# Kernel tuning notes

Measured on AMD Instinct MI355X. Metric: run time of the kernel, lower is better.

The kernel has to match this reference:

```python
"""Two-layer hybrid bidirectional encoder trunk applied to two request groups with shared weights.

Layer 0: windowed grouped-query attention (|t-s| <= 128) with ALiBi distance penalty and a learned
per-head sink logit, in banded 128-query blocks. Layer 1: bidirectional gated linear attention
(GLA, chunked) with low-rank data-dependent forget gates, separate gates per direction.
Each mixer branch is widened Mamba-style: the combined input projection also yields a SiLU gate
of the branch width multiplying the branch output before the output projection. Post-norm with
DeepNorm residual scaling: x <- LayerNorm(alpha * x + mixer(x)).

Inputs : x_prompt (BATCH, SEQ, D_MODEL), x_sample (DEC_BATCH, DEC_SEQ, D_MODEL), weights.
Outputs: (y_prompt (BATCH, SEQ, D_MODEL), y_sample (DEC_BATCH, DEC_SEQ, D_MODEL)).
"""
import jax, jax.numpy as jnp
from jax import lax
import numpy as np

D_MODEL = 1024
BATCH = 8
SEQ = 4096
DEPTH = 2
DEC_BATCH = 16
DEC_SEQ = 4096

A_HEADS = 16
A_KV_HEADS = 4
A_HEAD_DIM = D_MODEL // A_HEADS
A_WIDTH = A_HEADS * A_HEAD_DIM
A_KV_WIDTH = A_KV_HEADS * A_HEAD_DIM
WINDOW = 128
BLOCK = 128
A_SPLITS = (A_WIDTH, A_KV_WIDTH, A_KV_WIDTH, A_WIDTH)

G_HEADS = 4
G_KEY_WIDTH = D_MODEL // 2
G_VAL_WIDTH = D_MODEL
G_KEY_DIM = G_KEY_WIDTH // G_HEADS
G_VAL_DIM = G_VAL_WIDTH // G_HEADS
G_GATE_RANK = 16
G_GATE_TAU = 16.0
G_CHUNK = 64
G_SPLITS = (G_KEY_WIDTH, G_KEY_WIDTH, G_VAL_WIDTH, G_VAL_WIDTH, G_GATE_RANK, G_GATE_RANK)

LN_EPS = 1e-5
RMS_EPS = 1e-6
DN_ALPHA = (2 * DEPTH) ** 0.25
DN_BETA = (8 * DEPTH) ** -0.25


def _split(h, sizes):
    idx = [int(i) for i in np.cumsum(sizes)[:-1]]
    return jnp.split(h, idx, axis=-1)


def layer_norm(x, g, b):
    xf = x.astype(jnp.float32)
    mu = jnp.mean(xf, axis=-1, keepdims=True)
    var = jnp.mean(jnp.square(xf - mu), axis=-1, keepdims=True)
    y = (xf - mu) * lax.rsqrt(var + LN_EPS) * g.astype(jnp.float32) + b.astype(jnp.float32)
    return y.astype(x.dtype)


def alibi_slopes(n_heads):
    return jnp.asarray(2.0 ** (-8.0 * np.arange(1, n_heads + 1) / n_heads), dtype=jnp.float32)


def window_attention(q, k, v, sink):
    B, S, H, dh = q.shape
    KV = k.shape[2]
    rep = H // KV
    nb = S // BLOCK
    qb = (q * dh ** -0.5).reshape(B, nb, BLOCK, KV, rep, dh)
    pad = ((0, 0), (BLOCK, BLOCK), (0, 0), (0, 0))
    kp = jnp.pad(k, pad).reshape(B, nb + 2, BLOCK, KV, dh)
    vp = jnp.pad(v, pad).reshape(B, nb + 2, BLOCK, KV, dh)
    kw = jnp.concatenate([kp[:, :-2], kp[:, 1:-1], kp[:, 2:]], axis=2)
    vw = jnp.concatenate([vp[:, :-2], vp[:, 1:-1], vp[:, 2:]], axis=2)
    qi = jnp.arange(BLOCK)[:, None] + BLOCK
    kj = jnp.arange(3 * BLOCK)[None, :]
    dist = jnp.abs(qi - kj).astype(jnp.float32)
    in_win = dist <= WINDOW
    kpos = (jnp.arange(nb)[:, None] - 1) * BLOCK + jnp.arange(3 * BLOCK)[None, :]
    kvalid = (kpos >= 0) & (kpos < S)
    slopes = alibi_slopes(H).reshape(KV, rep)
    bias = -slopes[:, :, None, None] * dist
    sink_l = sink.astype(jnp.float32).reshape(KV, rep)

    def one_block(args):
        qn, kn, vn, valid = args
        s = jnp.einsum('bqgrd,bkgd->bgrqk', qn, kn).astype(jnp.float32) + bias
        s = jnp.where(in_win & valid[None, :], s, -1e30)
        sk = jnp.broadcast_to(sink_l[None, :, :, None, None], s.shape[:-1] + (1,))
        p = jax.nn.softmax(jnp.concatenate([s, sk], axis=-1), axis=-1)[..., :-1]
        return jnp.einsum('bgrqk,bkgd->bqgrd', p.astype(vn.dtype), vn)

    out = lax.map(one_block, (jnp.moveaxis(qb, 1, 0), jnp.moveaxis(kw, 1, 0),
                              jnp.moveaxis(vw, 1, 0), kvalid))
    return jnp.moveaxis(out, 0, 1).reshape(B, S, H * dh)


def gla_direction(q, k, v, log_a, inclusive):
    B, S, H, dk = q.shape
    dv = v.shape[-1]
    nc = S // G_CHUNK

    def chunks(t):
        return jnp.moveaxis(t.reshape(B, nc, G_CHUNK, H, t.shape[-1]), 1, 0)

    qc, kc, vc = chunks(q), chunks(k), chunks(v)
    cum = jnp.cumsum(chunks(log_a.astype(jnp.float32)), axis=2)
    idx = jnp.arange(G_CHUNK)
    mask = (idx[:, None] >= idx[None, :]) if inclusive else (idx[:, None] > idx[None, :])

    def step(state, xs):
        qn, kn, vn, bn = xs
        qf, kf, vf = qn.astype(jnp.float32), kn.astype(jnp.float32), vn.astype(jnp.float32)
        b_last = bn[:, -1]
        q_dec = qf * jnp.exp(bn)
        k_inv = kf * jnp.exp(-bn)
        k_tail = kf * jnp.exp(b_last[:, None] - bn)
        inter = jnp.einsum('bthk,bhkv->bthv', q_dec, state)
        att = jnp.where(mask, jnp.einsum('bthk,bshk->bhts', q_dec, k_inv), 0.0)
        intra = jnp.einsum('bhts,bshv->bthv', att, vf)
        new_state = jnp.exp(b_last)[..., None] * state + jnp.einsum('bshk,bshv->bhkv', k_tail, vf)
        return new_state, inter + intra

    state0 = jnp.zeros((B, H, dk, dv), jnp.float32)
    _, out = lax.scan(step, state0, (qc, kc, vc, cum))
    return jnp.moveaxis(out, 0, 1).reshape(B, S, H, dv)


def attn_mixer(x, w_in, sink, w_out):
    B, S, _ = x.shape
    q, k, v, gate = _split(x @ w_in, A_SPLITS)
    o = window_attention(q.reshape(B, S, A_HEADS, A_HEAD_DIM),
                         k.reshape(B, S, A_KV_HEADS, A_HEAD_DIM),
                         v.reshape(B, S, A_KV_HEADS, A_HEAD_DIM), sink)
    return (o * jax.nn.silu(gate)) @ w_out


def gla_mixer(x, w_in, w_gate_f, b_gate_f, w_gate_b, b_gate_b, head_norm, w_out):
    B, S, _ = x.shape
    q, k, v, gate, lr_f, lr_b = _split(x @ w_in, G_SPLITS)
    q = q.reshape(B, S, G_HEADS, G_KEY_DIM) * G_KEY_DIM ** -0.5
    k = k.reshape(B, S, G_HEADS, G_KEY_DIM)
    v = v.reshape(B, S, G_HEADS, G_VAL_DIM)
    log_f = (jax.nn.log_sigmoid((lr_f @ w_gate_f + b_gate_f).astype(jnp.float32)) / G_GATE_TAU
             ).reshape(B, S, G_HEADS, G_KEY_DIM)
    log_b = (jax.nn.log_sigmoid((lr_b @ w_gate_b + b_gate_b).astype(jnp.float32)) / G_GATE_TAU
             ).reshape(B, S, G_HEADS, G_KEY_DIM)
    o_f = gla_direction(q, k, v, log_f, True)
    flip = lambda t: jnp.flip(t, axis=1)
    o_b = flip(gla_direction(flip(q), flip(k), flip(v), flip(log_b), False))
    of = o_f + o_b
    of = of * lax.rsqrt(jnp.mean(jnp.square(of), axis=-1, keepdims=True) + RMS_EPS)
    o = (of.reshape(B, S, G_VAL_WIDTH) * head_norm.astype(jnp.float32)).astype(x.dtype)
    return (o * jax.nn.silu(gate)) @ w_out


def setup_inputs(seed: int = 0) -> dict:
    key = jax.random.key(seed)
    ks = jax.random.split(key, 20)
    n = lambda k, shape, scale: jax.random.normal(k, shape, jnp.float32) * scale
    D = D_MODEL
    return {
        "x_prompt": n(ks[0], (BATCH, SEQ, D), 1.0),
        "x_sample": n(ks[1], (DEC_BATCH, DEC_SEQ, D), 1.0),
        "l0_w_in": n(ks[2], (D, sum(A_SPLITS)), D ** -0.5),
        "l0_sink": n(ks[3], (A_HEADS,), 0.5),
        "l0_w_out": n(ks[4], (A_WIDTH, D), A_WIDTH ** -0.5 * DN_BETA),
        "l0_ln_g": 1.0 + n(ks[5], (D,), 0.02),
        "l0_ln_b": n(ks[6], (D,), 0.02),
        "l1_w_in": n(ks[7], (D, sum(G_SPLITS)), D ** -0.5),
        "l1_w_gate_f": n(ks[8], (G_GATE_RANK, G_KEY_WIDTH), G_GATE_RANK ** -0.5),
        "l1_b_gate_f": n(ks[9], (G_KEY_WIDTH,), 0.1),
        "l1_w_gate_b": n(ks[10], (G_GATE_RANK, G_KEY_WIDTH), G_GATE_RANK ** -0.5),
        "l1_b_gate_b": n(ks[11], (G_KEY_WIDTH,), 0.1),
        "l1_head_norm": 1.0 + n(ks[12], (G_VAL_WIDTH,), 0.02),
        "l1_w_out": n(ks[13], (G_VAL_WIDTH, D), G_VAL_WIDTH ** -0.5 * DN_BETA),
        "l1_ln_g": 1.0 + n(ks[14], (D,), 0.02),
        "l1_ln_b": n(ks[15], (D,), 0.02),
    }


def reference(x_prompt, x_sample, l0_w_in, l0_sink, l0_w_out, l0_ln_g, l0_ln_b,
              l1_w_in, l1_w_gate_f, l1_b_gate_f, l1_w_gate_b, l1_b_gate_b, l1_head_norm,
              l1_w_out, l1_ln_g, l1_ln_b):
    mixers = (attn_mixer, gla_mixer)
    layer_params = (
        ((l0_w_in, l0_sink, l0_w_out), l0_ln_g, l0_ln_b),
        ((l1_w_in, l1_w_gate_f, l1_b_gate_f, l1_w_gate_b, l1_b_gate_b, l1_head_norm, l1_w_out),
         l1_ln_g, l1_ln_b),
    )

    def trunk(x):
        for i in range(DEPTH):
            p, g, b = layer_params[i]
            x = layer_norm(DN_ALPHA * x + mixers[i % len(mixers)](x, *p), g, b)
        return x

    y_prompt = trunk(x_prompt)
    y_sample = trunk(x_sample)
    return (y_prompt, y_sample)
```

## Files before the change

### kernel.hip

```cpp
#include <hip/hip_runtime.h>
#include <hip/hip_cooperative_groups.h>
#include <cstdio>
namespace cg = cooperative_groups;

typedef unsigned short bf16_t;
typedef short bf16x8 __attribute__((ext_vector_type(8)));
typedef short s16x4 __attribute__((ext_vector_type(4)));
typedef float f32x16 __attribute__((ext_vector_type(16)));
typedef float f32x4 __attribute__((ext_vector_type(4)));
typedef float f32x2 __attribute__((ext_vector_type(2)));
typedef unsigned u32x4 __attribute__((ext_vector_type(4)));
typedef unsigned u32x2 __attribute__((ext_vector_type(2)));
typedef __bf16 bfv2 __attribute__((ext_vector_type(2)));
#define DI __device__ __forceinline__
#define MFMA32(a, b, c) __builtin_amdgcn_mfma_f32_32x32x16_bf16((a), (b), (c), 0, 0, 0)

constexpr int T_TOK = 98304, TP = 32768, SEQ = 4096, NSEQ = 24, D = 1024;
constexpr int NTHR = 512;
constexpr size_t MiB = 1048576;
constexpr size_t RB = 192 * MiB;
constexpr int LDS_BYTES = 147456;
constexpr float LOG2E = 1.4426950408889634f;
constexpr float DN_ALPHA = 1.4142135623730951f;

struct Params {
    const float *xp, *xs, *w0in, *sink, *w0out, *ln0g, *ln0b, *w1in, *wgf, *bgf, *wgb, *bgb, *hnorm, *w1out, *ln1g, *ln1b;
    float* out;
    unsigned char* ws;
};

DI unsigned pk2(float a, float b) { f32x2 v = {a, b}; bfv2 r = __builtin_convertvector(v, bfv2); return __builtin_bit_cast(unsigned, r); }
DI float bf_lo(unsigned u) { return __uint_as_float(u << 16); }
DI float bf_hi(unsigned u) { return __uint_as_float(u & 0xffff0000u); }
DI float bf2f(bf16_t v) { return __uint_as_float(((unsigned)v) << 16); }
DI bf16_t f2bf(float a) { return (bf16_t)(pk2(a, 0.f) & 0xffffu); }
DI bf16x8 pack8(const f32x16& x, int s) {
    u32x4 p = {pk2(x[8 * s], x[8 * s + 1]), pk2(x[8 * s + 2], x[8 * s + 3]), pk2(x[8 * s + 4], x[8 * s + 5]), pk2(x[8 * s + 6], x[8 * s + 7])};
    return __builtin_bit_cast(bf16x8, p);
}
DI bf16x8 cat44(s16x4 lo, s16x4 hi) { return __builtin_shufflevector(lo, hi, 0, 1, 2, 3, 4, 5, 6, 7); }
DI int opq_tid() { int t = threadIdx.x; asm volatile("" : "+v"(t)); return t; }
DI float silu(float x) { return x / (1.0f + __expf(-x)); }
DI const float* xrow(const Params& p, int t) { return t < TP ? p.xp + (size_t)t * D : p.xs + (size_t)(t - TP) * D; }

constexpr size_t WS_WT0IN = 0, WS_WT0OUT = WS_WT0IN + 2560 * 1024 * 2, WS_WT1IN = WS_WT0OUT + 1024 * 1024 * 2, WS_WT1OUT = WS_WT1IN + 3104 * 1024 * 2;
constexpr size_t WS_A0 = 16 * MiB, WS_A1 = WS_A0 + RB, WS_A2 = WS_A1 + RB, WS_A3 = WS_A2 + RB, WS_A4 = WS_A3 + RB, WS_A5 = WS_A4 + RB;
constexpr size_t WS_K0 = WS_A3, WS_V0T = WS_A3 + 48 * MiB;
constexpr size_t WS_ELF = WS_A5, WS_ELB = WS_A5 + 1536 * 512 * 4;

DI void phase_convert(const Params& p, unsigned char* smem) {
    bf16_t* xb = (bf16_t*)(p.ws + WS_A0);
    const int tid = opq_tid();
    const size_t n8 = (size_t)T_TOK * D / 8;
    for (size_t i = (size_t)blockIdx.x * NTHR + tid; i < n8; i += (size_t)gridDim.x * NTHR) {
        const size_t e = i * 8; const int t = (int)(e >> 10);
        const float* src = xrow(p, t) + (e & 1023);
        const f32x4 a = *(const f32x4*)src, b = *(const f32x4*)(src + 4);
        u32x4 o = {pk2(a[0], a[1]), pk2(a[2], a[3]), pk2(b[0], b[1]), pk2(b[2], b[3])};
        *(u32x4*)(xb + e) = o;
    }
    float* tile = (float*)smem;
    for (int u = blockIdx.x; u < 3856; u += gridDim.x) {
        int v = u; const float* W; bf16_t* Wt; int N;
        if (v < 1280) { W = p.w0in; Wt = (bf16_t*)(p.ws + WS_WT0IN); N = 2560; }
        else if ((v -= 1280) < 512) { W = p.w0out; Wt = (bf16_t*)(p.ws + WS_WT0OUT); N = 1024; }
        else if ((v -= 512) < 1552) { W = p.w1in; Wt = (bf16_t*)(p.ws + WS_WT1IN); N = 3104; }
        else { v -= 1552; W = p.w1out; Wt = (bf16_t*)(p.ws + WS_WT1OUT); N = 1024; }
        const int nn32 = N / 32, nt = v % nn32, kt = v / nn32;
#pragma unroll
        for (int q = 0; q < 4; ++q) { const int e = tid + NTHR * q, kk = e >> 5, nn = e & 31; tile[kk * 33 + nn] = W[(size_t)(kt * 64 + kk) * N + nt * 32 + nn]; }
        __syncthreads();
#pragma unroll
        for (int q = 0; q < 2; ++q) { const int e = tid + NTHR * q, nn = e >> 5, kp = e & 31;
            *(unsigned*)(Wt + (size_t)(nt * 32 + nn) * 1024 + kt * 64 + 2 * kp) = pk2(tile[(2 * kp) * 33 + nn], tile[(2 * kp + 1) * 33 + nn]); }
        __syncthreads();
    }
}

DI void gemm_kloop(const bf16_t* __restrict__ P, const bf16_t* __restrict__ Q, unsigned char* smem, f32x16 (&acc)[4][2], int tid) {
    const int lane = tid & 63, wid = tid >> 6, wi = wid >> 2, wj = wid & 3, r = lane & 31, h = lane >> 5;
    const int crow = tid >> 3, ccol = (tid & 7) * 8;
#pragma unroll
    for (int a = 0; a < 4; ++a)
#pragma unroll
        for (int b = 0; b < 2; ++b)
#pragma unroll
            for (int i = 0; i < 16; ++i) acc[a][b][i] = 0.f;
    u32x4 rp[4], rq[4];
    const bf16_t* gp = P + (size_t)crow * 1024 + ccol;
    const bf16_t* gq = Q + (size_t)crow * 1024 + ccol;
    unsigned char* sw = smem + (crow * 72 + ccol) * 2;
#pragma unroll
    for (int u = 0; u < 4; ++u) { rp[u] = *(const u32x4*)(gp + (size_t)u * 64 * 1024); rq[u] = *(const u32x4*)(gq + (size_t)u * 64 * 1024); }
#pragma unroll
    for (int u = 0; u < 4; ++u) { *(u32x4*)(sw + u * 64 * 144) = rp[u]; *(u32x4*)(sw + 36864 + u * 64 * 144) = rq[u]; }
#pragma unroll
    for (int u = 0; u < 4; ++u) { rp[u] = *(const u32x4*)(gp + (size_t)u * 64 * 1024 + 64); rq[u] = *(const u32x4*)(gq + (size_t)u * 64 * 1024 + 64); }
    __syncthreads();
    const unsigned char* fpb = smem + ((wi * 128 + r) * 72 + h * 8) * 2;
    const unsigned char* fqb = smem + 36864 + ((wj * 64 + r) * 72 + h * 8) * 2;
    for (int kt = 0; kt < 16; ++kt) {
        const int cur = kt & 1;
        if (kt + 1 < 16) {
            unsigned char* d = sw + (cur ^ 1) * 73728;
#pragma unroll
            for (int u = 0; u < 4; ++u) { *(u32x4*)(d + u * 64 * 144) = rp[u]; *(u32x4*)(d + 36864 + u * 64 * 144) = rq[u]; }
            if (kt + 2 < 16) {
#pragma unroll
                for (int u = 0; u < 4; ++u) { rp[u] = *(const u32x4*)(gp + (size_t)u * 64 * 1024 + (kt + 2) * 64); rq[u] = *(const u32x4*)(gq + (size_t)u * 64 * 1024 + (kt + 2) * 64); }
            }
        }
        __builtin_amdgcn_sched_barrier(0);
        const unsigned char* bp = fpb + cur * 73728;
        const unsigned char* bq = fqb + cur * 73728;
#pragma unroll
        for (int s = 0; s < 4; ++s) {
            bf16x8 fp[4], fq[2];
#pragma unroll
            for (int a = 0; a < 4; ++a) fp[a] = *(const bf16x8*)(bp + a * 32 * 144 + s * 32);
#pragma unroll
            for (int b = 0; b < 2; ++b) fq[b] = *(const bf16x8*)(bq + b * 32 * 144 + s * 32);
#pragma unroll
            for (int a = 0; a < 4; ++a)
#pragma unroll
                for (int b = 0; b < 2; ++b) acc[a][b] = MFMA32(fp[a], fq[b], acc[a][b]);
        }
        __syncthreads();
    }
}

template <class TF, class ST> DI void gemm_tile_bf16(const bf16_t* __restrict__ P, const bf16_t* __restrict__ Q, unsigned char* smem, TF tf, ST st) {
    const int tid = opq_tid(), lane = tid & 63, wid = tid >> 6, wi = wid >> 2, wj = wid & 3, r = lane & 31, h = lane >> 5;
    f32x16 acc[4][2];
    gemm_kloop(P, Q, smem, acc, tid);
#pragma unroll
    for (int a = 0; a < 4; ++a)
#pragma unroll
        for (int b = 0; b < 2; ++b)
#pragma unroll
            for (int g = 0; g < 4; ++g) {
                const int i0 = wi * 128 + a * 32 + 8 * g + 4 * h, j = wj * 64 + b * 32 + r;
                f32x4 v = {acc[a][b][4 * g], acc[a][b][4 * g + 1], acc[a][b][4 * g + 2], acc[a][b][4 * g + 3]};
                v = tf(v, i0, j);
                u32x2 o = {pk2(v[0], v[1]), pk2(v[2], v[3])};
                *(u32x2*)(smem + j * 528 + i0 * 2) = o;
            }
    __syncthreads();
#pragma unroll 4
    for (int q = 0; q < 16; ++q) {
        const int c = tid + NTHR * q, j = c >> 5, ch = c & 31;
        const u32x4 w = *(const u32x4*)(smem + j * 528 + ch * 16);
        st(j, ch * 8, w);
    }
    __syncthreads();
}

template <class EP> DI void gemm_tile_f32(const bf16_t* __restrict__ P, const bf16_t* __restrict__ Q, unsigned char* smem, EP ep) {
    const int tid = opq_tid(), lane = tid & 63, wid = tid >> 6, wi = wid >> 2, wj = wid & 3, r = lane & 31, h = lane >> 5;
    f32x16 acc[4][2];
    gemm_kloop(P, Q, smem, acc, tid);
#pragma unroll
    for (int pass = 0; pass < 2; ++pass) {
        if ((wj >> 1) == pass) {
#pragma unroll
            for (int a = 0; a < 4; ++a)
#pragma unroll
                for (int b = 0; b < 2; ++b)
#pragma unroll
                    for (int g = 0; g < 4; ++g) {
                        const int i0 = wi * 128 + a * 32 + 8 * g + 4 * h, jl = (wj & 1) * 64 + b * 32 + r;
                        f32x4 v = {acc[a][b][4 * g], acc[a][b][4 * g + 1], acc[a][b][4 * g + 2], acc[a][b][4 * g + 3]};
                        *(f32x4*)(smem + (jl * 260 + i0) * 4) = v;
                    }
        }
        __syncthreads();
#pragma unroll 4
        for (int q = 0; q < 16; ++q) {
            const int c = tid + NTHR * q, jl = c >> 6, ch = c & 63;
            const f32x4 v = *(const f32x4*)(smem + (jl * 260 + ch * 4) * 4);
            ep(pass * 128 + jl, ch * 4, v);
        }
        __syncthreads();
    }
}

DI bool gemm_unit(int it, int nN, int& pm, int& nt) {
    const int G = gridDim.x;
    if ((G & 7) == 0) {
        const int xcd = blockIdx.x & 7, l = blockIdx.x >> 3, per = G >> 3;
        const int u = it * per + l;
        if (u >= 48 * nN) return false;
        pm = (u / nN) * 8 + xcd; nt = u % nN; return true;
    } else {
        const int u = it * G + blockIdx.x;
        if (u >= 384 * nN) return false;
        pm = u / nN; nt = u % nN; return true;
    }
}

DI size_t qk_off(int sq, int hd, int ch) { return ((size_t)((sq * 4 + hd) * 64 + ch)) * 16384; }
DI size_t v1_off(int sq, int hd, int ch) { return ((size_t)((sq * 4 + hd) * 64 + ch)) * 16384; }
DI void st_bf4(bf16_t* dst, f32x4 v) { u32x2 o = {pk2(v[0], v[1]), pk2(v[2], v[3])}; *(u32x2*)dst = o; }

DI void phase_in0(const Params& p, unsigned char* smem) {
    const bf16_t* xb = (const bf16_t*)(p.ws + WS_A0);
    const bf16_t* wt = (const bf16_t*)(p.ws + WS_WT0IN);
    bf16_t* Q0 = (bf16_t*)(p.ws + WS_A1); bf16_t* G0 = (bf16_t*)(p.ws + WS_A2); bf16_t* K0 = (bf16_t*)(p.ws + WS_K0); bf16_t* V0t = (bf16_t*)(p.ws + WS_V0T);
    int pm, nt;
    auto ident = [](f32x4 v, int, int) { return v; };
    for (int it = 0; gemm_unit(it, 10, pm, nt); ++it) {
        const bf16_t* A = xb + (size_t)pm * 256 * 1024;
        const bf16_t* B = wt + (size_t)nt * 256 * 1024;
        const int t0 = pm * 256;
        if (nt == 5) {
            const int sq = t0 >> 12, tl = t0 & 4095;
            gemm_tile_bf16(A, B, smem, ident, [&](int j, int i, u32x4 w) { *(u32x4*)(V0t + ((size_t)(sq * 256 + j)) * 4096 + tl + i) = w; });
        } else if (nt < 4) {
            gemm_tile_bf16(B, A, smem, ident, [&](int j, int i, u32x4 w) { *(u32x4*)(Q0 + (size_t)(t0 + j) * 1024 + nt * 256 + i) = w; });
        } else if (nt == 4) {
            gemm_tile_bf16(B, A, smem, ident, [&](int j, int i, u32x4 w) { *(u32x4*)(K0 + (size_t)(t0 + j) * 256 + i) = w; });
        } else {
            gemm_tile_bf16(B, A, smem, [](f32x4 v, int, int) { return (f32x4){silu(v[0]), silu(v[1]), silu(v[2]), silu(v[3])}; },
                           [&](int j, int i, u32x4 w) { *(u32x4*)(G0 + (size_t)(t0 + j) * 1024 + (nt - 6) * 256 + i) = w; });
        }
    }
}

DI void phase_attn(const Params& p, unsigned char* smem) {
    const bf16_t* Q0 = (const bf16_t*)(p.ws + WS_A1); const bf16_t* G0 = (const bf16_t*)(p.ws + WS_A2);
    const bf16_t* K0 = (const bf16_t*)(p.ws + WS_K0); const bf16_t* V0t = (const bf16_t*)(p.ws + WS_V0T);
    bf16_t* og = (bf16_t*)(p.ws + WS_A0);
    bf16_t* sK = (bf16_t*)smem;
    bf16_t* sVt = (bf16_t*)(smem + 55296);
    const int tid = opq_tid(), lane = tid & 63, wid = tid >> 6, r = lane & 31, h = lane >> 5;
    for (int u = blockIdx.x; u < NSEQ * 32 * 4; u += gridDim.x) {
        const int g = u & 3, n = (u >> 2) & 31, sq = u >> 7;
        const int kbase = (n - 1) * 128;
        __syncthreads();
#pragma unroll
        for (int q = 0; q < 6; ++q) {
            const int c = tid + NTHR * q, row = c >> 3, cc = c & 7, kpos = kbase + row;
            if (kpos >= 0 && kpos < SEQ) *(u32x4*)(sK + row * 72 + cc * 8) = *(const u32x4*)(K0 + ((size_t)sq * SEQ + kpos) * 256 + g * 64 + cc * 8);
        }
#pragma unroll
        for (int q = 0; q < 6; ++q) {
            const int c = tid + NTHR * q, row = c / 48, cc = c % 48, kpos = kbase + cc * 8;
            if (kpos >= 0 && kpos < SEQ) *(u32x4*)(sVt + row * 392 + cc * 8) = *(const u32x4*)(V0t + ((size_t)(sq * 256 + g * 64 + row)) * 4096 + kpos);
        }
        __syncthreads();
        const int head = wid >> 1, hq = g * 4 + head;
        const float slope2 = exp2f(-0.5f * (float)(hq + 1)) * LOG2E;
        const float sink2 = p.sink[hq] * LOG2E;
        for (int e = 0; e < 2; ++e) {
            const int sub = (wid & 1) * 2 + e;
            const int t0 = n * 128 + sub * 32;
            const size_t trow = (size_t)sq * SEQ + t0 + r;
            bf16x8 qf[4];
#pragma unroll
            for (int s = 0; s < 4; ++s) qf[s] = *(const bf16x8*)(Q0 + trow * 1024 + hq * 64 + s * 16 + h * 8);
            f32x16 o0, o1;
#pragma unroll
            for (int i = 0; i < 16; ++i) { o0[i] = 0.f; o1[i] = 0.f; }
            float mrun = sink2, lsum = (h == 0) ? 1.0f : 0.0f;
            for (int m = -4; m <= 4; ++m) {
                const int kb = t0 + 32 * m;
                if (kb < 0 || kb >= SEQ) continue;
                const int kl = kb - kbase;
                f32x16 st;
#pragma unroll
                for (int i = 0; i < 16; ++i) st[i] = 0.f;
#pragma unroll
                for (int s = 0; s < 4; ++s) { const bf16x8 kf = *(const bf16x8*)(sK + (kl + r) * 72 + s * 16 + h * 8); st = MFMA32(kf, qf[s], st); }
                const float fd0 = (float)(r - 32 * m - 4 * h);
                float mx = -3.0e38f;
#pragma unroll
                for (int i = 0; i < 16; ++i) {
                    const float fd = fabsf(fd0 - (float)((i & 3) + 8 * (i >> 2)));
                    float sc = st[i] * (0.125f * LOG2E) - slope2 * fd;
                    sc = (fd <= 128.0f) ? sc : -3.0e38f;
                    st[i] = sc; mx = fmaxf(mx, sc);
                }
                mx = fmaxf(mx, __shfl_xor(mx, 32));
                const float mnew = fmaxf(mrun, mx);
                const float al = exp2f(mrun - mnew);
                mrun = mnew;
                float ps = 0.f;
#pragma unroll
                for (int i = 0; i < 16; ++i) { const float pe = exp2f(st[i] - mnew); st[i] = pe; ps += pe; }
                lsum = lsum * al + ps;
#pragma unroll
                for (int i = 0; i < 16; ++i) { o0[i] *= al; o1[i] *= al; }
#pragma unroll
                for (int s2 = 0; s2 < 2; ++s2) {
                    const bf16x8 pf = pack8(st, s2);
                    const bf16_t* vb = sVt + r * 392 + kl + 16 * s2 + 4 * h;
                    const bf16x8 v0 = cat44(*(const s16x4*)vb, *(const s16x4*)(vb + 8));
                    const bf16x8 v1 = cat44(*(const s16x4*)(vb + 32 * 392), *(const s16x4*)(vb + 32 * 392 + 8));
                    o0 = MFMA32(v0, pf, o0);
                    o1 = MFMA32(v1, pf, o1);
                }
            }
            const float inv = 1.0f / (lsum + __shfl_xor(lsum, 32));
#pragma unroll
            for (int dt = 0; dt < 2; ++dt)
#pragma unroll
                for (int gq = 0; gq < 4; ++gq) {
                    const int col = hq * 64 + dt * 32 + 8 * gq + 4 * h;
                    const u32x2 gt = *(const u32x2*)(G0 + trow * 1024 + col);
                    const f32x16& oo = dt ? o1 : o0;
                    f32x4 v = {oo[4 * gq] * inv * bf_lo(gt[0]), oo[4 * gq + 1] * inv * bf_hi(gt[0]), oo[4 * gq + 2] * inv * bf_lo(gt[1]), oo[4 * gq + 3] * inv * bf_hi(gt[1])};
                    st_bf4(og + trow * 1024 + col, v);
                }
        }
    }
}

template <bool L1> DI void phase_out(const Params& p, unsigned char* smem) {
    const bf16_t* A0 = (const bf16_t*)(p.ws + (L1 ? WS_A2 : WS_A0));
    const bf16_t* wt = (const bf16_t*)(p.ws + (L1 ? WS_WT1OUT : WS_WT0OUT));
    const bf16_t* x1b = (const bf16_t*)(p.ws + WS_A0);
    int pm, nt;
    for (int it = 0; gemm_unit(it, 4, pm, nt); ++it) {
        const bf16_t* A = A0 + (size_t)pm * 256 * 1024;
        const bf16_t* B = wt + (size_t)nt * 256 * 1024;
        const int t0 = pm * 256;
        gemm_tile_f32(B, A, smem, [&](int j, int i, f32x4 v) {
            const int t = t0 + j, c = nt * 256 + i;
            f32x4 xr;
            if (L1) { const u32x2 xv = *(const u32x2*)(x1b + (size_t)t * 1024 + c); xr = (f32x4){bf_lo(xv[0]), bf_hi(xv[0]), bf_lo(xv[1]), bf_hi(xv[1])}; }
            else xr = *(const f32x4*)(xrow(p, t) + c);
            *(f32x4*)(p.out + (size_t)t * 1024 + c) = xr * DN_ALPHA + v;
        });
    }
}

template <bool FINAL> DI void phase_ln(const Params& p) {
    const float* gw = FINAL ? p.ln1g : p.ln0g; const float* bw = FINAL ? p.ln1b : p.ln0b;
    bf16_t* x1b = (bf16_t*)(p.ws + WS_A0);
    const int tid = opq_tid(), lane = tid & 63, wid = tid >> 6;
    for (int row = blockIdx.x * 8 + wid; row < T_TOK; row += gridDim.x * 8) {
        float* src = p.out + (size_t)row * 1024;
        f32x4 v[4]; float s = 0.f;
#pragma unroll
        for (int u = 0; u < 4; ++u) { v[u] = *(const f32x4*)(src + u * 256 + lane * 4); s += (v[u][0] + v[u][1]) + (v[u][2] + v[u][3]); }
#pragma unroll
        for (int o = 1; o < 64; o <<= 1) s += __shfl_xor(s, o);
        const float mu = s * (1.0f / 1024.0f);
        float q = 0.f;
#pragma unroll
        for (int u = 0; u < 4; ++u) { v[u] -= mu; q += (v[u][0] * v[u][0] + v[u][1] * v[u][1]) + (v[u][2] * v[u][2] + v[u][3] * v[u][3]); }
#pragma unroll
        for (int o = 1; o < 64; o <<= 1) q += __shfl_xor(q, o);
        const float rstd = rsqrtf(q * (1.0f / 1024.0f) + 1e-5f);
#pragma unroll
        for (int u = 0; u < 4; ++u) {
            const f32x4 gg = *(const f32x4*)(gw + u * 256 + lane * 4), bb = *(const f32x4*)(bw + u * 256 + lane * 4);
            const f32x4 y = v[u] * rstd * gg + bb;
            if (FINAL) *(f32x4*)(src + u * 256 + lane * 4) = y;
            else st_bf4(x1b + (size_t)row * 1024 + u * 256 + lane * 4, y);
        }
    }
}

DI void phase_in1(const Params& p, unsigned char* smem) {
    const bf16_t* x1b = (const bf16_t*)(p.ws + WS_A0);
    const bf16_t* wt = (const bf16_t*)(p.ws + WS_WT1IN);
    bf16_t* QK1 = (bf16_t*)(p.ws + WS_A1); bf16_t* V1t = (bf16_t*)(p.ws + WS_A2); bf16_t* G1 = (bf16_t*)(p.ws + WS_A3);
    int pm, nt;
    for (int it = 0; gemm_unit(it, 12, pm, nt); ++it) {
        const bf16_t* A = x1b + (size_t)pm * 256 * 1024;
        const bf16_t* B = wt + (size_t)nt * 256 * 1024;
        const int t0 = pm * 256;
        if (nt >= 4 && nt < 8) {
            const int sq = t0 >> 12, tl = t0 & 4095;
            gemm_tile_bf16(A, B, smem, [](f32x4 v, int, int) { return v; },
                           [&](int j, int i, u32x4 w) { *(u32x4*)(V1t + v1_off(sq, nt - 4, (tl + i) >> 6) + j * 64 + (i & 63)) = w; });
        } else if (nt < 4) {
            const float sc = nt < 2 ? 0.08838834764831845f : 1.0f;
            gemm_tile_bf16(B, A, smem, [&](f32x4 v, int, int) { return v * sc; },
                           [&](int j, int i, u32x4 w) { const int t = t0 + j, f = (nt & 1) * 256 + i;
                               *(u32x4*)(QK1 + qk_off(t >> 12, f >> 7, (t >> 6) & 63) + (nt >> 1) * 8192 + (t & 63) * 128 + (f & 127)) = w; });
        } else {
            gemm_tile_bf16(B, A, smem, [](f32x4 v, int, int) { return (f32x4){silu(v[0]), silu(v[1]), silu(v[2]), silu(v[3])}; },
                           [&](int j, int i, u32x4 w) { *(u32x4*)(G1 + (size_t)(t0 + j) * 1024 + (nt - 8) * 256 + i) = w; });
        }
    }
}

DI void phase_gates(const Params& p, unsigned char* smem) {
    const bf16_t* x1b = (const bf16_t*)(p.ws + WS_A0);
    const bf16_t* wlr = (const bf16_t*)(p.ws + WS_WT1IN) + (size_t)3072 * 1024;
    bf16_t* QK1 = (bf16_t*)(p.ws + WS_A1);
    bf16_t* QKf = (bf16_t*)(p.ws + WS_A4);
    float* part = (float*)smem;
    bf16_t* sIn = (bf16_t*)smem;
    bf16_t* sOut = (bf16_t*)(smem + 32768);
    float* sTot = (float*)(smem + 98304);
    float* lr = (float*)(smem + 102400);
    const int tid = opq_tid(), lane = tid & 63, wid = tid >> 6, r = lane & 31, h = lane >> 5;
    const int c = tid & 127, grp = tid >> 7;
    for (int cg = blockIdx.x; cg < T_TOK / 64; cg += gridDim.x) {
        const int tb = cg * 64, sq = cg >> 6, ch = cg & 63;
        {
            f32x16 a0, a1;
#pragma unroll
            for (int i = 0; i < 16; ++i) { a0[i] = 0.f; a1[i] = 0.f; }
#pragma unroll
            for (int s = 0; s < 8; ++s) {
                const int k = wid * 128 + s * 16 + h * 8;
                const bf16x8 bq = *(const bf16x8*)(wlr + (size_t)r * 1024 + k);
                const bf16x8 x0 = *(const bf16x8*)(x1b + (size_t)(tb + r) * 1024 + k);
                const bf16x8 x1 = *(const bf16x8*)(x1b + (size_t)(tb + 32 + r) * 1024 + k);
                a0 = MFMA32(x0, bq, a0); a1 = MFMA32(x1, bq, a1);
            }
            __syncthreads();
#pragma unroll
            for (int i = 0; i < 16; ++i) {
                const int t = (i & 3) + 8 * (i >> 2) + 4 * h;
                part[wid * 2048 + t * 32 + r] = a0[i];
                part[wid * 2048 + (t + 32) * 32 + r] = a1[i];
            }
            __syncthreads();
#pragma unroll
            for (int q = 0; q < 4; ++q) { const int e = tid + NTHR * q; float s = 0.f;
#pragma unroll
                for (int w = 0; w < 8; ++w) s += part[w * 2048 + e];
                lr[e] = s; }
            __syncthreads();
        }
#pragma unroll 1
        for (int hd = 0; hd < 4; ++hd) {
            bf16_t* gin = QK1 + qk_off(sq, hd, ch);
            bf16_t* gf = QKf + qk_off(sq, hd, ch);
#pragma unroll
            for (int q = 0; q < 4; ++q) *(u32x4*)(sIn + (tid + NTHR * q) * 8) = *(const u32x4*)(gin + (tid + NTHR * q) * 8);
            float pl[2][16];
#pragma unroll
            for (int dir = 0; dir < 2; ++dir) {
                const float* wg = (dir ? p.wgb : p.wgf) + hd * 128 + c;
                float w[16];
#pragma unroll
                for (int q = 0; q < 16; ++q) w[q] = wg[q * 512];
                const float bg = (dir ? p.bgb : p.bgf)[hd * 128 + c];
// ... 128 lines not shown
            for (int a = 0; a < 2; ++a)
#pragma unroll
                for (int s2 = 0; s2 < 2; ++s2) {
                    const bf16_t* vb = sVt + (dvs + r) * 72 + 32 * a + 16 * s2 + 4 * h;
                    const bf16x8 va = cat44(*(const s16x4*)vb, *(const s16x4*)(vb + 8));
                    const bf16x8 p0 = *(const bf16x8*)(sAtt + ((a * 2 + 0) * 2 + s2) * 512 + lane * 8);
                    const bf16x8 p1 = *(const bf16x8*)(sAtt + ((a * 2 + 1) * 2 + s2) * 512 + lane * 8);
                    o0 = MFMA32(va, p0, o0);
                    o1 = MFMA32(va, p1, o1);
                }
            {
                const size_t tbase = (size_t)sq * SEQ + ch * 64;
#pragma unroll
                for (int g = 0; g < 4; ++g) {
                    f32x4 v0 = {o0[4 * g], o0[4 * g + 1], o0[4 * g + 2], o0[4 * g + 3]};
                    f32x4 v1 = {o1[4 * g], o1[4 * g + 1], o1[4 * g + 2], o1[4 * g + 3]};
                    st_bf4(od + (tbase + r) * 1024 + hd * 256 + dvs + 8 * g + 4 * h, v0);
                    st_bf4(od + (tbase + 32 + r) * 1024 + hd * 256 + dvs + 8 * g + 4 * h, v1);
                }
            }
            __builtin_amdgcn_sched_barrier(0);
#pragma unroll
            for (int d4 = 0; d4 < 4; ++d4) {
#pragma unroll
                for (int s4 = 0; s4 < 4; ++s4) {
                    const bf16x8 ka = cat44(tr_read(trb + (16 * s4) * 136 + 32 * d4), tr_read(trb + (16 * s4 + 4) * 136 + 32 * d4));
                    const bf16x8 vb = *(const bf16x8*)(sVt + (dvs + r) * 72 + 16 * s4 + 8 * h);
                    S[d4] = MFMA32(ka, vb, S[d4]);
                }
            }
#pragma unroll
            for (int d4 = 0; d4 < 4; ++d4)
#pragma unroll
                for (int g = 0; g < 4; ++g) {
                    const f32x4 e4 = *(const f32x4*)(sEL + ch * 128 + 32 * d4 + 8 * g + 4 * h);
                    S[d4][4 * g] *= e4[0]; S[d4][4 * g + 1] *= e4[1]; S[d4][4 * g + 2] *= e4[2]; S[d4][4 * g + 3] *= e4[3];
                }
            __syncthreads();
            if (stp + 1 < 64) swrite();
            __syncthreads();
        }
    }
}

DI void phase_combine(const Params& p) {
    const bf16_t* of = (const bf16_t*)p.out; const bf16_t* ob = of + (size_t)T_TOK * 1024;
    const bf16_t* G1 = (const bf16_t*)(p.ws + WS_A3);
    bf16_t* og = (bf16_t*)(p.ws + WS_A2);
    const int tid = opq_tid(), lane = tid & 63, wid = tid >> 6;
    for (int row = blockIdx.x * 8 + wid; row < T_TOK; row += gridDim.x * 8) {
        const size_t base = (size_t)row * 1024 + lane * 16;
        float v[16]; float ss = 0.f;
#pragma unroll
        for (int q = 0; q < 2; ++q) {
            const u32x4 a = *(const u32x4*)(of + base + q * 8), b = *(const u32x4*)(ob + base + q * 8);
#pragma unroll
            for (int j = 0; j < 4; ++j) { v[q * 8 + 2 * j] = bf_lo(a[j]) + bf_lo(b[j]); v[q * 8 + 2 * j + 1] = bf_hi(a[j]) + bf_hi(b[j]); }
        }
#pragma unroll
        for (int j = 0; j < 16; ++j) ss += v[j] * v[j];
#pragma unroll
        for (int o = 1; o < 16; o <<= 1) ss += __shfl_xor(ss, o);
        const float rstd = rsqrtf(ss * (1.0f / 256.0f) + 1e-6f);
#pragma unroll
        for (int q = 0; q < 2; ++q) {
            const u32x4 gt = *(const u32x4*)(G1 + base + q * 8);
            const f32x4 h0 = *(const f32x4*)(p.hnorm + lane * 16 + q * 8), h1 = *(const f32x4*)(p.hnorm + lane * 16 + q * 8 + 4);
            u32x4 o;
            o[0] = pk2(v[q * 8 + 0] * rstd * h0[0] * bf_lo(gt[0]), v[q * 8 + 1] * rstd * h0[1] * bf_hi(gt[0]));
            o[1] = pk2(v[q * 8 + 2] * rstd * h0[2] * bf_lo(gt[1]), v[q * 8 + 3] * rstd * h0[3] * bf_hi(gt[1]));
            o[2] = pk2(v[q * 8 + 4] * rstd * h1[0] * bf_lo(gt[2]), v[q * 8 + 5] * rstd * h1[1] * bf_hi(gt[2]));
            o[3] = pk2(v[q * 8 + 6] * rstd * h1[2] * bf_lo(gt[3]), v[q * 8 + 7] * rstd * h1[3] * bf_hi(gt[3]));
            *(u32x4*)(og + base + q * 8) = o;
        }
    }
}

__global__ void __launch_bounds__(NTHR) fwd_megakernel(Params p) {
    extern __shared__ __attribute__((aligned(16))) unsigned char smem[];
    cg::grid_group grid = cg::this_grid();
    phase_convert(p, smem);      grid.sync();
    phase_in0(p, smem);          grid.sync();
    phase_attn(p, smem);         grid.sync();
    phase_out<false>(p, smem);   grid.sync();
    phase_ln<false>(p);          grid.sync();
    phase_in1(p, smem);          grid.sync();
    phase_gates(p, smem);        grid.sync();
    phase_gla(p, smem);          grid.sync();
    phase_combine(p);            grid.sync();
    phase_out<true>(p, smem);    grid.sync();
    phase_ln<true>(p);
}

extern "C" void kernel_launch(void* const* d_in, const int* in_sizes, int n_in, void* d_out, int out_size, void* d_ws, size_t ws_size, hipStream_t stream) {
    static int grid_blocks = 0;
    if (!grid_blocks) {
        int dev = 0, cus = 0, per_cu = 0;
        hipGetDevice(&dev);
        hipDeviceGetAttribute(&cus, hipDeviceAttributeMultiprocessorCount, dev);
        hipFuncSetAttribute((const void*)fwd_megakernel, hipFuncAttributeMaxDynamicSharedMemorySize, LDS_BYTES);
        hipOccupancyMaxActiveBlocksPerMultiprocessor(&per_cu, (const void*)fwd_megakernel, NTHR, LDS_BYTES);
        if (per_cu < 1) { fprintf(stderr, "occupancy query says %d blocks/CU\n", per_cu); per_cu = 1; }
        grid_blocks = cus * per_cu;
        if (ws_size < WS_A5 + 8 * MiB) fprintf(stderr, "workspace too small: %zu\n", ws_size);
    }
    Params p{};
    p.xp = (const float*)d_in[0]; p.xs = (const float*)d_in[1]; p.w0in = (const float*)d_in[2]; p.sink = (const float*)d_in[3];
    p.w0out = (const float*)d_in[4]; p.ln0g = (const float*)d_in[5]; p.ln0b = (const float*)d_in[6]; p.w1in = (const float*)d_in[7];
    p.wgf = (const float*)d_in[8]; p.bgf = (const float*)d_in[9]; p.wgb = (const float*)d_in[10]; p.bgb = (const float*)d_in[11];
    p.hnorm = (const float*)d_in[12]; p.w1out = (const float*)d_in[13]; p.ln1g = (const float*)d_in[14]; p.ln1b = (const float*)d_in[15];
    p.out = (float*)d_out; p.ws = (unsigned char*)d_ws;
    void* args[] = {&p};
    hipError_t e = hipLaunchCooperativeKernel((const void*)fwd_megakernel, dim3(grid_blocks), dim3(NTHR), args, LDS_BYTES, stream);
    if (e != hipSuccess) fprintf(stderr, "cooperative launch failed: %s (grid %d)\n", hipGetErrorString(e), grid_blocks);
}
```

Baseline: 4.146 ms.

## Fuse output projection with LayerNorm via cross-block stats and interleave attention query tiles

```diff
diff --git a/kernel.hip b/kernel.hip
--- a/kernel.hip
+++ b/kernel.hip
@@ -47,6 +47,7 @@
 constexpr size_t WS_A0 = 16 * MiB, WS_A1 = WS_A0 + RB, WS_A2 = WS_A1 + RB, WS_A3 = WS_A2 + RB, WS_A4 = WS_A3 + RB, WS_A5 = WS_A4 + RB;
 constexpr size_t WS_K0 = WS_A3, WS_V0T = WS_A3 + 48 * MiB;
 constexpr size_t WS_ELF = WS_A5, WS_ELB = WS_A5 + 1536 * 512 * 4;
+constexpr size_t WS_STAT0 = WS_A5 + 6 * MiB, WS_STAT1 = WS_STAT0 + 3 * MiB, WS_CNT = WS_STAT1 + 3 * MiB;
 
 DI void phase_convert(const Params& p, unsigned char* smem) {
     bf16_t* xb = (bf16_t*)(p.ws + WS_A0);
@@ -59,6 +60,7 @@
         u32x4 o = {pk2(a[0], a[1]), pk2(a[2], a[3]), pk2(b[0], b[1]), pk2(b[2], b[3])};
         *(u32x4*)(xb + e) = o;
     }
+    if (blockIdx.x == 0) for (int i = tid; i < 768; i += NTHR) ((unsigned*)(p.ws + WS_CNT))[i] = 0u;
     float* tile = (float*)smem;
     for (int u = blockIdx.x; u < 3856; u += gridDim.x) {
         int v = u; const float* W; bf16_t* Wt; int N;
@@ -87,15 +89,16 @@
 #pragma unroll
             for (int i = 0; i < 16; ++i) acc[a][b][i] = 0.f;
     u32x4 rp[4], rq[4];
-    const bf16_t* gp = P + (size_t)crow * 1024 + ccol;
-    const bf16_t* gq = Q + (size_t)crow * 1024 + ccol;
+    const unsigned char* Pb = (const unsigned char*)P;
+    const unsigned char* Qb = (const unsigned char*)Q;
+    const unsigned voff = (unsigned)(crow * 1024 + ccol) * 2u;
     unsigned char* sw = smem + (crow * 72 + ccol) * 2;
 #pragma unroll
-    for (int u = 0; u < 4; ++u) { rp[u] = *(const u32x4*)(gp + (size_t)u * 64 * 1024); rq[u] = *(const u32x4*)(gq + (size_t)u * 64 * 1024); }
+    for (int u = 0; u < 4; ++u) { rp[u] = *(const u32x4*)(Pb + (size_t)u * 131072 + voff); rq[u] = *(const u32x4*)(Qb + (size_t)u * 131072 + voff); }
 #pragma unroll
     for (int u = 0; u < 4; ++u) { *(u32x4*)(sw + u * 64 * 144) = rp[u]; *(u32x4*)(sw + 36864 + u * 64 * 144) = rq[u]; }
 #pragma unroll
-    for (int u = 0; u < 4; ++u) { rp[u] = *(const u32x4*)(gp + (size_t)u * 64 * 1024 + 64); rq[u] = *(const u32x4*)(gq + (size_t)u * 64 * 1024 + 64); }
+    for (int u = 0; u < 4; ++u) { rp[u] = *(const u32x4*)(Pb + (size_t)u * 131072 + 128 + voff); rq[u] = *(const u32x4*)(Qb + (size_t)u * 131072 + 128 + voff); }
     __syncthreads();
     const unsigned char* fpb = smem + ((wi * 128 + r) * 72 + h * 8) * 2;
     const unsigned char* fqb = smem + 36864 + ((wj * 64 + r) * 72 + h * 8) * 2;
@@ -106,8 +109,10 @@
 #pragma unroll
             for (int u = 0; u < 4; ++u) { *(u32x4*)(d + u * 64 * 144) = rp[u]; *(u32x4*)(d + 36864 + u * 64 * 144) = rq[u]; }
             if (kt + 2 < 16) {
-#pragma unroll
-                for (int u = 0; u < 4; ++u) { rp[u] = *(const u32x4*)(gp + (size_t)u * 64 * 1024 + (kt + 2) * 64); rq[u] = *(const u32x4*)(gq + (size_t)u * 64 * 1024 + (kt + 2) * 64); }
+                const unsigned char* Pk = Pb + (kt + 2) * 128;
+                const unsigned char* Qk = Qb + (kt + 2) * 128;
+#pragma unroll
+                for (int u = 0; u < 4; ++u) { rp[u] = *(const u32x4*)(Pk + (size_t)u * 131072 + voff); rq[u] = *(const u32x4*)(Qk + (size_t)u * 131072 + voff); }
             }
         }
         __builtin_amdgcn_sched_barrier(0);
@@ -229,7 +234,7 @@
 DI void phase_attn(const Params& p, unsigned char* smem) {
     const bf16_t* Q0 = (const bf16_t*)(p.ws + WS_A1); const bf16_t* G0 = (const bf16_t*)(p.ws + WS_A2);
     const bf16_t* K0 = (const bf16_t*)(p.ws + WS_K0); const bf16_t* V0t = (const bf16_t*)(p.ws + WS_V0T);
-    bf16_t* og = (bf16_t*)(p.ws + WS_A0);
+    bf16_t* og = (bf16_t*)(p.ws + WS_A4);
     bf16_t* sK = (bf16_t*)smem;
     bf16_t* sVt = (bf16_t*)(smem + 55296);
     const int tid = opq_tid(), lane = tid & 63, wid = tid >> 6, r = lane & 31, h = lane >> 5;
@@ -237,77 +242,96 @@
         const int g = u & 3, n = (u >> 2) & 31, sq = u >> 7;
         const int kbase = (n - 1) * 128;
         __syncthreads();
+        const u32x4 zero4 = {0u, 0u, 0u, 0u};
 #pragma unroll
         for (int q = 0; q < 6; ++q) {
             const int c = tid + NTHR * q, row = c >> 3, cc = c & 7, kpos = kbase + row;
-            if (kpos >= 0 && kpos < SEQ) *(u32x4*)(sK + row * 72 + cc * 8) = *(const u32x4*)(K0 + ((size_t)sq * SEQ + kpos) * 256 + g * 64 + cc * 8);
+            *(u32x4*)(sK + row * 72 + cc * 8) = (kpos >= 0 && kpos < SEQ) ? *(const u32x4*)(K0 + ((size_t)sq * SEQ + kpos) * 256 + g * 64 + cc * 8) : zero4;
         }
 #pragma unroll
         for (int q = 0; q < 6; ++q) {
             const int c = tid + NTHR * q, row = c / 48, cc = c % 48, kpos = kbase + cc * 8;
-            if (kpos >= 0 && kpos < SEQ) *(u32x4*)(sVt + row * 392 + cc * 8) = *(const u32x4*)(V0t + ((size_t)(sq * 256 + g * 64 + row)) * 4096 + kpos);
+            *(u32x4*)(sVt + row * 392 + cc * 8) = (kpos >= 0 && kpos < SEQ) ? *(const u32x4*)(V0t + ((size_t)(sq * 256 + g * 64 + row)) * 4096 + kpos) : zero4;
         }
         __syncthreads();
         const int head = wid >> 1, hq = g * 4 + head;
         const float slope2 = exp2f(-0.5f * (float)(hq + 1)) * LOG2E;
         const float sink2 = p.sink[hq] * LOG2E;
+        const int tq0 = n * 128 + (wid & 1) * 64;
+        bf16x8 qf[2][4];
+        f32x16 o0[2], o1[2];
+        float mrun[2], lsum[2];
+#pragma unroll
         for (int e = 0; e < 2; ++e) {
-            const int sub = (wid & 1) * 2 + e;
-            const int t0 = n * 128 + sub * 32;
-            const size_t trow = (size_t)sq * SEQ + t0 + r;
-            bf16x8 qf[4];
-#pragma unroll
-            for (int s = 0; s < 4; ++s) qf[s] = *(const bf16x8*)(Q0 + trow * 1024 + hq * 64 + s * 16 + h * 8);
-            f32x16 o0, o1;
-#pragma unroll
-            for (int i = 0; i < 16; ++i) { o0[i] = 0.f; o1[i] = 0.f; }
-            float mrun = sink2, lsum = (h == 0) ? 1.0f : 0.0f;
-            for (int m = -4; m <= 4; ++m) {
-                const int kb = t0 + 32 * m;
-                if (kb < 0 || kb >= SEQ) continue;
-                const int kl = kb - kbase;
-                f32x16 st;
-#pragma unroll
-                for (int i = 0; i < 16; ++i) st[i] = 0.f;
-#pragma unroll
-                for (int s = 0; s < 4; ++s) { const bf16x8 kf = *(const bf16x8*)(sK + (kl + r) * 72 + s * 16 + h * 8); st = MFMA32(kf, qf[s], st); }
-                const float fd0 = (float)(r - 32 * m - 4 * h);
+            const size_t trow = (size_t)sq * SEQ + tq0 + 32 * e + r;
+#pragma unroll
+            for (int s = 0; s < 4; ++s) qf[e][s] = *(const bf16x8*)(Q0 + trow * 1024 + hq * 64 + s * 16 + h * 8);
+#pragma unroll
+            for (int i = 0; i < 16; ++i) { o0[e][i] = 0.f; o1[e][i] = 0.f; }
+            mrun[e] = sink2; lsum[e] = (h == 0) ? 1.0f : 0.0f;
+        }
+        for (int m = -4; m <= 4; ++m) {
+            const bool edge = (m == -4) || (m == 4);
+            f32x16 st[2];
+            int kl[2]; bool ok[2];
+#pragma unroll
+            for (int e = 0; e < 2; ++e) {
+                const int kb = tq0 + 32 * e + 32 * m;
+                ok[e] = (kb >= 0) && (kb < SEQ);
+                kl[e] = kb - kbase;
+#pragma unroll
+                for (int i = 0; i < 16; ++i) st[e][i] = 0.f;
+#pragma unroll
+                for (int s = 0; s < 4; ++s) { const bf16x8 kf = *(const bf16x8*)(sK + (kl[e] + r) * 72 + s * 16 + h * 8); st[e] = MFMA32(kf, qf[e][s], st[e]); }
+            }
+            const float fd0 = (float)(r - 32 * m - 4 * h);
+#pragma unroll
+            for (int e = 0; e < 2; ++e) {
                 float mx = -3.0e38f;
+                const bool msk = edge || !ok[e];
 #pragma unroll
                 for (int i = 0; i < 16; ++i) {
                     const float fd = fabsf(fd0 - (float)((i & 3) + 8 * (i >> 2)));
-                    float sc = st[i] * (0.125f * LOG2E) - slope2 * fd;
-                    sc = (fd <= 128.0f) ? sc : -3.0e38f;
-                    st[i] = sc; mx = fmaxf(mx, sc);
+                    float sc = st[e][i] * (0.125f * LOG2E) - slope2 * fd;
+                    if (msk) sc = (ok[e] && fd <= 128.0f) ? sc : -3.0e38f;
+                    st[e][i] = sc; mx = fmaxf(mx, sc);
                 }
                 mx = fmaxf(mx, __shfl_xor(mx, 32));
-                const float mnew = fmaxf(mrun, mx);
-                const float al = exp2f(mrun - mnew);
-                mrun = mnew;
+                const float mnew = fmaxf(mrun[e], mx);
+                const float al = __builtin_amdgcn_exp2f(mrun[e] - mnew);
+                mrun[e] = mnew;
                 float ps = 0.f;
 #pragma unroll
-                for (int i = 0; i < 16; ++i) { const float pe = exp2f(st[i] - mnew); st[i] = pe; ps += pe; }
-                lsum = lsum * al + ps;
-#pragma unroll
-                for (int i = 0; i < 16; ++i) { o0[i] *= al; o1[i] *= al; }
+                for (int i = 0; i < 16; ++i) { const float pe = __builtin_amdgcn_exp2f(st[e][i] - mnew); st[e][i] = pe; ps += pe; }
+                lsum[e] = lsum[e] * al + ps;
+                if (__any(al != 1.0f)) {
+#pragma unroll
+                    for (int i = 0; i < 16; ++i) { o0[e][i] *= al; o1[e][i] *= al; }
+                }
+            }
+#pragma unroll
+            for (int e = 0; e < 2; ++e)
 #pragma unroll
                 for (int s2 = 0; s2 < 2; ++s2) {
-                    const bf16x8 pf = pack8(st, s2);
-                    const bf16_t* vb = sVt + r * 392 + kl + 16 * s2 + 4 * h;
+                    const bf16x8 pf = pack8(st[e], s2);
+                    const bf16_t* vb = sVt + r * 392 + kl[e] + 16 * s2 + 4 * h;
                     const bf16x8 v0 = cat44(*(const s16x4*)vb, *(const s16x4*)(vb + 8));
                     const bf16x8 v1 = cat44(*(const s16x4*)(vb + 32 * 392), *(const s16x4*)(vb + 32 * 392 + 8));
-                    o0 = MFMA32(v0, pf, o0);
-                    o1 = MFMA32(v1, pf, o1);
-                }
-            }
-            const float inv = 1.0f / (lsum + __shfl_xor(lsum, 32));
+                    o0[e] = MFMA32(v0, pf, o0[e]);
+                    o1[e] = MFMA32(v1, pf, o1[e]);
+                }
+        }
+#pragma unroll
+        for (int e = 0; e < 2; ++e) {
+            const size_t trow = (size_t)sq * SEQ + tq0 + 32 * e + r;
+            const float inv = 1.0f / (lsum[e] + __shfl_xor(lsum[e], 32));
 #pragma unroll
             for (int dt = 0; dt < 2; ++dt)
 #pragma unroll
                 for (int gq = 0; gq < 4; ++gq) {
                     const int col = hq * 64 + dt * 32 + 8 * gq + 4 * h;
                     const u32x2 gt = *(const u32x2*)(G0 + trow * 1024 + col);
-                    const f32x16& oo = dt ? o1 : o0;
+                    const f32x16& oo = dt ? o1[e] : o0[e];
                     f32x4 v = {oo[4 * gq] * inv * bf_lo(gt[0]), oo[4 * gq + 1] * inv * bf_hi(gt[0]), oo[4 * gq + 2] * inv * bf_lo(gt[1]), oo[4 * gq + 3] * inv * bf_hi(gt[1])};
                     st_bf4(og + trow * 1024 + col, v);
                 }
@@ -315,50 +339,79 @@
     }
 }
 
-template <bool L1> DI void phase_out(const Params& p, unsigned char* smem) {
-    const bf16_t* A0 = (const bf16_t*)(p.ws + (L1 ? WS_A2 : WS_A0));
+template <bool L1> DI void phase_out_ln(const Params& p, unsigned char* smem) {
+    const bf16_t* Ain = (const bf16_t*)(p.ws + (L1 ? WS_A2 : WS_A4));
     const bf16_t* wt = (const bf16_t*)(p.ws + (L1 ? WS_WT1OUT : WS_WT0OUT));
-    const bf16_t* x1b = (const bf16_t*)(p.ws + WS_A0);
+    bf16_t* x1b = (bf16_t*)(p.ws + WS_A0);
+    float* stats = (float*)(p.ws + (L1 ? WS_STAT1 : WS_STAT0));
+    unsigned* cnt = (unsigned*)(p.ws + WS_CNT) + (L1 ? 384 : 0);
+    const float* gw = L1 ? p.ln1g : p.ln0g; const float* bw = L1 ? p.ln1b : p.ln0b;
     int pm, nt;
     for (int it = 0; gemm_unit(it, 4, pm, nt); ++it) {
-        const bf16_t* A = A0 + (size_t)pm * 256 * 1024;
+        const bf16_t* A = Ain + (size_t)pm * 256 * 1024;
         const bf16_t* B = wt + (size_t)nt * 256 * 1024;
         const int t0 = pm * 256;
-        gemm_tile_f32(B, A, smem, [&](int j, int i, f32x4 v) {
-            const int t = t0 + j, c = nt * 256 + i;
+        const int tid = opq_tid(), lane = tid & 63, wid = tid >> 6, wi = wid >> 2, wj = wid & 3, r = lane & 31, h = lane >> 5;
+        {
+            f32x16 acc[4][2];
+            gemm_kloop(B, A, smem, acc, tid);
+#pragma unroll
+            for (int a = 0; a < 4; ++a)
+#pragma unroll
+                for (int b = 0; b < 2; ++b)
+#pragma unroll
+                    for (int g = 0; g < 4; ++g) {
+                        const int i0 = wi * 128 + a * 32 + 8 * g + 4 * h, j = wj * 64 + b * 32 + r;
+                        u32x2 o = {pk2(acc[a][b][4 * g], acc[a][b][4 * g + 1]), pk2(acc[a][b][4 * g + 2], acc[a][b][4 * g + 3])};
+                        *(u32x2*)(smem + j * 528 + i0 * 2) = o;
+                    }
+        }
+        __builtin_amdgcn_sched_barrier(0);
+        __syncthreads();
+        __builtin_amdgcn_sched_barrier(0);
+        const int col = nt * 256 + lane * 4;
+        auto hrow = [&](int row) -> f32x4 {
+            const int t = t0 + row;
+            const u32x2 mv = *(const u32x2*)(smem + row * 528 + lane * 8);
             f32x4 xr;
-            if (L1) { const u32x2 xv = *(const u32x2*)(x1b + (size_t)t * 1024 + c); xr = (f32x4){bf_lo(xv[0]), bf_hi(xv[0]), bf_lo(xv[1]), bf_hi(xv[1])}; }
-            else xr = *(const f32x4*)(xrow(p, t) + c);
-            *(f32x4*)(p.out + (size_t)t * 1024 + c) = xr * DN_ALPHA + v;
-        });
-    }
-}
-
-template <bool FINAL> DI void phase_ln(const Params& p) {
-    const float* gw = FINAL ? p.ln1g : p.ln0g; const float* bw = FINAL ? p.ln1b : p.ln0b;
-    bf16_t* x1b = (bf16_t*)(p.ws + WS_A0);
-    const int tid = opq_tid(), lane = tid & 63, wid = tid >> 6;
-    for (int row = blockIdx.x * 8 + wid; row < T_TOK; row += gridDim.x * 8) {
-        float* src = p.out + (size_t)row * 1024;
-        f32x4 v[4]; float s = 0.f;
-#pragma unroll
-        for (int u = 0; u < 4; ++u) { v[u] = *(const f32x4*)(src + u * 256 + lane * 4); s += (v[u][0] + v[u][1]) + (v[u][2] + v[u][3]); }
-#pragma unroll
-        for (int o = 1; o < 64; o <<= 1) s += __shfl_xor(s, o);
-        const float mu = s * (1.0f / 1024.0f);
-        float q = 0.f;
-#pragma unroll
-        for (int u = 0; u < 4; ++u) { v[u] -= mu; q += (v[u][0] * v[u][0] + v[u][1] * v[u][1]) + (v[u][2] * v[u][2] + v[u][3] * v[u][3]); }
-#pragma unroll
-        for (int o = 1; o < 64; o <<= 1) q += __shfl_xor(q, o);
-        const float rstd = rsqrtf(q * (1.0f / 1024.0f) + 1e-5f);
-#pragma unroll
-        for (int u = 0; u < 4; ++u) {
-            const f32x4 gg = *(const f32x4*)(gw + u * 256 + lane * 4), bb = *(const f32x4*)(bw + u * 256 + lane * 4);
-            const f32x4 y = v[u] * rstd * gg + bb;
-            if (FINAL) *(f32x4*)(src + u * 256 + lane * 4) = y;
-            else st_bf4(x1b + (size_t)row * 1024 + u * 256 + lane * 4, y);
-        }
+            if (L1) { const u32x2 xv = *(const u32x2*)(x1b + (size_t)t * 1024 + col); xr = (f32x4){bf_lo(xv[0]), bf_hi(xv[0]), bf_lo(xv[1]), bf_hi(xv[1])}; }
+            else xr = *(const f32x4*)(xrow(p, t) + col);
+            return xr * DN_ALPHA + (f32x4){bf_lo(mv[0]), bf_hi(mv[0]), bf_lo(mv[1]), bf_hi(mv[1])};
+        };
+#pragma unroll 4
+        for (int q = 0; q < 32; ++q) {
+            const int row = wid + 8 * q, t = t0 + row;
+            const f32x4 hv = hrow(row);
+            float s1 = (hv[0] + hv[1]) + (hv[2] + hv[3]);
+            float s2 = (hv[0] * hv[0] + hv[1] * hv[1]) + (hv[2] * hv[2] + hv[3] * hv[3]);
+#pragma unroll
+            for (int o = 1; o < 64; o <<= 1) { s1 += __shfl_xor(s1, o); s2 += __shfl_xor(s2, o); }
+            if (lane < 2) __hip_atomic_store(stats + ((size_t)t * 4 + nt) * 2 + lane, lane ? s2 : s1, __ATOMIC_RELAXED, __HIP_MEMORY_SCOPE_AGENT);
+        }
+        asm volatile("s_waitcnt vmcnt(0)" ::: "memory");
+        __syncthreads();
+        if (tid == 0) {
+            __hip_atomic_fetch_add(cnt + pm, 1u, __ATOMIC_RELEASE, __HIP_MEMORY_SCOPE_AGENT);
+            int polls = 0;
+            while (__hip_atomic_load(cnt + pm, __ATOMIC_RELAXED, __HIP_MEMORY_SCOPE_AGENT) < 4u && polls < (1 << 22)) { __builtin_amdgcn_s_sleep(2); ++polls; }
+            __builtin_amdgcn_fence(__ATOMIC_ACQUIRE, "agent");
+        }
+        __syncthreads();
+        const f32x4 gg = *(const f32x4*)(gw + col), bb = *(const f32x4*)(bw + col);
+#pragma unroll 4
+        for (int q = 0; q < 32; ++q) {
+            const int row = wid + 8 * q, t = t0 + row;
+            float sv = 0.f;
+            if (lane < 8) sv = __hip_atomic_load(stats + (size_t)t * 8 + lane, __ATOMIC_RELAXED, __HIP_MEMORY_SCOPE_AGENT);
+            sv += __shfl_xor(sv, 2); sv += __shfl_xor(sv, 4);
+            const float s1 = __shfl(sv, 0), s2 = __shfl(sv, 1);
+            const float mu = s1 * (1.0f / 1024.0f);
+            const float rstd = rsqrtf(fmaxf(s2 * (1.0f / 1024.0f) - mu * mu, 0.f) + 1e-5f);
+            const f32x4 y = (hrow(row) - mu) * rstd * gg + bb;
+            if (L1) *(f32x4*)(p.out + (size_t)t * 1024 + col) = y;
+            else st_bf4(x1b + (size_t)t * 1024 + col, y);
+        }
+        __syncthreads();
     }
 }
 
@@ -653,14 +706,12 @@
     phase_convert(p, smem);      grid.sync();
     phase_in0(p, smem);          grid.sync();
     phase_attn(p, smem);         grid.sync();
-    phase_out<false>(p, smem);   grid.sync();
-    phase_ln<false>(p);          grid.sync();
+    phase_out_ln<false>(p, smem); grid.sync();
     phase_in1(p, smem);          grid.sync();
     phase_gates(p, smem);        grid.sync();
     phase_gla(p, smem);          grid.sync();
     phase_combine(p);            grid.sync();
-    phase_out<true>(p, smem);    grid.sync();
-    phase_ln<true>(p);
+    phase_out_ln<true>(p, smem);
 }
 
 extern "C" void kernel_launch(void* const* d_in, const int* in_sizes, int n_in, void* d_out, int out_size, void* d_ws, size_t ws_size, hipStream_t stream) {
@@ -673,7 +724,7 @@
         hipOccupancyMaxActiveBlocksPerMultiprocessor(&per_cu, (const void*)fwd_megakernel, NTHR, LDS_BYTES);
         if (per_cu < 1) { fprintf(stderr, "occupancy query says %d blocks/CU\n", per_cu); per_cu = 1; }
         grid_blocks = cus * per_cu;
-        if (ws_size < WS_A5 + 8 * MiB) fprintf(stderr, "workspace too small: %zu\n", ws_size);
+        if (ws_size < WS_A5 + 16 * MiB) fprintf(stderr, "workspace too small: %zu\n", ws_size);
     }
     Params p{};
     p.xp = (const float*)d_in[0]; p.xs = (const float*)d_in[1]; p.w0in = (const float*)d_in[2]; p.sink = (const float*)d_in[3];
```

After: 3.940 ms. 1.05x faster.
